# Kernel tuning notes

Hardware: AMD Instinct MI355X
Metric: run time of the kernel (lower is better)

The kernel has to match this reference:

```python
import math
import jax, jax.numpy as jnp
from jax import lax


D_MODEL = 1024
BATCH = 32
SEQ = 256
DEPTH = 4
DEC_BATCH = 2
DEC_SEQ = 4096
PAST_LEN = 256

GRID_W = 64
N_MIXERS = 4
N_MLA = (DEPTH + 3) // 4
N_DIFF = (DEPTH + 2) // 4
N_GQA = (DEPTH + 1) // 4
N_LRU = DEPTH // 4
EPS = 1e-6
ROPE_THETA = 10000.0
Q_BLOCK = 128
FFN_HIDDEN = -(-8 * D_MODEL // (3 * 256)) * 256
MLA_HEADS = 8
MLA_NOPE = 128
MLA_ROPE = 64
MLA_V = 128
MLA_Q_RANK = 384
MLA_KV_RANK = 256
DIFF_HD = 64
DIFF_HEADS = D_MODEL // (2 * DIFF_HD)
GQA_HD = 128
GQA_Q_HEADS = D_MODEL // GQA_HD
GQA_KV_HEADS = 2
D_RNN = D_MODEL
LRU_BLOCKS = 8
LRU_BLK = D_RNN // LRU_BLOCKS
CONV_W = 4
CONV_LEFT = 1
LRU_C = 8.0


def rmsnorm(x, g):
    xf = x.astype(jnp.float32)
    y = xf * lax.rsqrt(jnp.mean(xf * xf, axis=-1, keepdims=True) + EPS)
    return (y * g.astype(jnp.float32)).astype(x.dtype)


def axial_rope(n_tok, rot_dim):
    rows = n_tok // GRID_W
    row = jnp.repeat(jnp.arange(rows), GRID_W).astype(jnp.float32)
    col = jnp.tile(jnp.arange(GRID_W), rows).astype(jnp.float32)
    n_freq = rot_dim // 4
    inv = ROPE_THETA ** (-jnp.arange(n_freq, dtype=jnp.float32) / n_freq)
    ang = jnp.concatenate([row[:, None] * inv, col[:, None] * inv], axis=-1)
    return jnp.cos(ang), jnp.sin(ang)


def apply_rope(x, cos, sin):
    half = x.shape[-1] // 2
    shape = (1, x.shape[1]) + (1,) * (x.ndim - 3) + (half,)
    cos, sin = cos.reshape(shape), sin.reshape(shape)
    xf = x.astype(jnp.float32)
    x1, x2 = xf[..., :half], xf[..., half:]
    return jnp.concatenate([x1 * cos - x2 * sin, x1 * sin + x2 * cos], axis=-1).astype(x.dtype)


def blocked_attention(q, k, v):
    b, s, hq, dq = q.shape
    hkv, dv = k.shape[2], v.shape[-1]
    g = hq // hkv
    nb = s // Q_BLOCK
    scale = dq ** -0.5
    qb = jnp.moveaxis(q.reshape(b, nb, Q_BLOCK, hkv, g, dq), 1, 0)

    def attend(qblk):
        sc = jnp.einsum('bqhgd,bkhd->bhgqk', qblk, k).astype(jnp.float32) * scale
        p = jax.nn.softmax(sc, axis=-1).astype(v.dtype)
        return jnp.einsum('bhgqk,bkhd->bqhgd', p, v)

    o = lax.map(attend, qb)
    return jnp.moveaxis(o, 0, 1).reshape(b, s, hq, dv)


def mla_mixer(h, w_in, g_cq, g_ckv, w_uq, w_ukv, g_qk, w_o, ctx):
    b, s, _ = h.shape
    proj = h @ w_in
    cq = rmsnorm(proj[..., :MLA_Q_RANK], g_cq)
    ckv = rmsnorm(proj[..., MLA_Q_RANK:MLA_Q_RANK + MLA_KV_RANK], g_ckv)
    kr = rmsnorm(proj[..., MLA_Q_RANK + MLA_KV_RANK:], g_qk[1, MLA_NOPE:])
    q = (cq @ w_uq).reshape(b, s, MLA_HEADS, MLA_NOPE + MLA_ROPE)
    q_nope = rmsnorm(q[..., :MLA_NOPE], g_qk[0, :MLA_NOPE])
    q_rope = rmsnorm(q[..., MLA_NOPE:], g_qk[0, MLA_NOPE:])
    keys_ckv, keys_kr = ckv, kr
    if ctx is not None:
        cos, sin = axial_rope(s, MLA_ROPE)
        q_rope = apply_rope(q_rope, cos, sin)
        keys_ckv = jnp.concatenate([ctx[0], ckv], axis=1)
        keys_kr = jnp.concatenate([ctx[1], apply_rope(kr, cos, sin)], axis=1)
    l = keys_ckv.shape[1]
    kv = (keys_ckv @ w_ukv).reshape(b, l, MLA_HEADS, MLA_NOPE + MLA_V)
    k_nope = rmsnorm(kv[..., :MLA_NOPE], g_qk[1, :MLA_NOPE])
    k = jnp.concatenate([k_nope, jnp.broadcast_to(keys_kr[:, :, None, :], (b, l, MLA_HEADS, MLA_ROPE))], axis=-1)
    o = blocked_attention(jnp.concatenate([q_nope, q_rope], axis=-1), k, kv[..., MLA_NOPE:])
    return o.reshape(b, s, MLA_HEADS * MLA_V) @ w_o, (ckv, kr)


def diff_mixer(h, w_in, g_qk, lam, g_sub, w_o, lambda_init, ctx):
    b, s, _ = h.shape
    q, k, v = jnp.split(h @ w_in, 3, axis=-1)
    q = rmsnorm(q.reshape(b, s, DIFF_HEADS, 2, DIFF_HD), g_qk[0])
    k = rmsnorm(k.reshape(b, s, DIFF_HEADS, 2, DIFF_HD), g_qk[1])
    v = v.reshape(b, s, DIFF_HEADS, 2 * DIFF_HD)
    keys, vals = k, v
    if ctx is not None:
        cos, sin = axial_rope(s, DIFF_HD)
        q = apply_rope(q, cos, sin)
        keys = jnp.concatenate([ctx[0], apply_rope(k, cos, sin)], axis=1)
        vals = jnp.concatenate([ctx[1], v], axis=1)
    lam = lam.astype(jnp.float32)
    lam_full = jnp.exp(jnp.sum(lam[0] * lam[1])) - jnp.exp(jnp.sum(lam[2] * lam[3])) + lambda_init
    o1 = blocked_attention(q[:, :, :, 0], keys[:, :, :, 0], vals)
    o2 = blocked_attention(q[:, :, :, 1], keys[:, :, :, 1], vals)
    o = o1.astype(jnp.float32) - lam_full * o2.astype(jnp.float32)
    o = (rmsnorm(o, g_sub) * (1.0 - lambda_init)).astype(h.dtype)
    return o.reshape(b, s, DIFF_HEADS * 2 * DIFF_HD) @ w_o, (k, v)


def gqa_mixer(h, w_in, g_qk, w_o, ctx):
    b, s, _ = h.shape
    nq, nk = GQA_Q_HEADS * GQA_HD, GQA_KV_HEADS * GQA_HD
    proj = h @ w_in
    q = rmsnorm(proj[..., :nq].reshape(b, s, GQA_Q_HEADS, GQA_HD), g_qk[0])
    k = rmsnorm(proj[..., nq:nq + nk].reshape(b, s, GQA_KV_HEADS, GQA_HD), g_qk[1])
    v = proj[..., nq + nk:].reshape(b, s, GQA_KV_HEADS, GQA_HD)
    keys, vals = k, v
    if ctx is not None:
        cos, sin = axial_rope(s, GQA_HD)
        q = apply_rope(q, cos, sin)
        keys = jnp.concatenate([ctx[0], apply_rope(k, cos, sin)], axis=1)
        vals = jnp.concatenate([ctx[1], v], axis=1)
    o = blocked_attention(q, keys, vals)
    return o.reshape(b, s, nq) @ w_o, (k, v)


def centred_conv(x, w, bias):
    s = x.shape[1]
    xp = jnp.pad(x, ((0, 0), (CONV_LEFT, CONV_W - 1 - CONV_LEFT), (0, 0)))
    y = xp[:, 0:s] * w[0]
    for t in range(1, CONV_W):
        y = y + xp[:, t:t + s] * w[t]
    return y + bias


def _linear_combine(e1, e2):
    a1, b1 = e1
    a2, b2 = e2
    return a1 * a2, a2 * b1 + b2


def rglru_scan(x, w_gate, b_gate, lam, h0):
    b, s, _ = x.shape
    xb = x.reshape(b, s, LRU_BLOCKS, LRU_BLK)
    g = jnp.einsum('bsnk,gnkj->gbsnj', xb, w_gate).reshape(2, b, s, D_RNN)
    g = g.astype(jnp.float32) + b_gate.astype(jnp.float32)[:, None, None, :]
    r, i = jax.nn.sigmoid(g[0]), jax.nn.sigmoid(g[1])
    log_a = -LRU_C * r * jax.nn.softplus(-lam.astype(jnp.float32))
    a = jnp.exp(log_a)
    u = jnp.sqrt(-jnp.expm1(2.0 * log_a)) * (i * x.astype(jnp.float32))
    if h0 is not None:
        u = u.at[:, 0].add(a[:, 0] * h0)
    _, hs = lax.associative_scan(_linear_combine, (a, u), axis=1)
    return hs


def lru_mixer(h, w_in, conv_w, conv_b, w_gate, b_gate, lam, w_out, ctx):
    gate_branch, xr = jnp.split(h @ w_in, 2, axis=-1)
    xr = centred_conv(xr, conv_w, conv_b)
    h0f = None if ctx is None else ctx[0][:, 0].astype(jnp.float32)
    h0b = None if ctx is None else ctx[0][:, 1].astype(jnp.float32)
    hf = rglru_scan(xr, w_gate[0], b_gate[0], lam[0], h0f)
    hb = jnp.flip(rglru_scan(jnp.flip(xr, axis=1), w_gate[1], b_gate[1], lam[1], h0b), axis=1)
    y = (hf + hb).astype(h.dtype) * jax.nn.gelu(gate_branch)
    state = jnp.stack([hf[:, -1], hb[:, 0]], axis=1)
    return y @ w_out, (state,)


def swiglu(h, w_in, w_out):
    gte, up = jnp.split(h @ w_in, 2, axis=-1)
    return (jax.nn.silu(gte) * up) @ w_out


def setup_inputs(seed: int = 0) -> dict:
    key = jax.random.key(seed)
    ks = iter(jax.random.split(key, 48))
    D = D_MODEL

    def nrm(shape, scale=1.0):
        return jax.random.normal(next(ks), shape, jnp.float32) * scale

    def gain(shape):
        return 1.0 + nrm(shape, 0.02)

    u = jax.random.uniform(next(ks), (N_LRU, 2, D_RNN), jnp.float32, 0.9, 0.999)
    a0 = u ** (1.0 / LRU_C)
    lru_lambda = jnp.log(a0 / (1.0 - a0))
    return {
        "x_prompt": nrm((BATCH, SEQ, D)),
        "x_sample": nrm((DEC_BATCH, DEC_SEQ, D)),
        "cache_mla_ckv": nrm((DEC_BATCH, N_MLA, PAST_LEN, MLA_KV_RANK)),
        "cache_mla_krope": nrm((DEC_BATCH, N_MLA, PAST_LEN, MLA_ROPE)),
        "cache_diff_k": nrm((DEC_BATCH, N_DIFF, PAST_LEN, DIFF_HEADS, 2, DIFF_HD)),
        "cache_diff_v": nrm((DEC_BATCH, N_DIFF, PAST_LEN, DIFF_HEADS, 2 * DIFF_HD)),
        "cache_gqa_k": nrm((DEC_BATCH, N_GQA, PAST_LEN, GQA_KV_HEADS, GQA_HD)),
        "cache_gqa_v": nrm((DEC_BATCH, N_GQA, PAST_LEN, GQA_KV_HEADS, GQA_HD)),
        "state_lru_h": nrm((DEC_BATCH, N_LRU, 2, D_RNN), 0.5),
        "c": nrm((DEC_BATCH, D)),
        "c_ctx": nrm((D,)),
        "w_mod": nrm((DEPTH, D, 6 * D), 0.5 * D ** -0.5),
        "b_mod": nrm((DEPTH, 6 * D), 0.01),
        "g_norm1": gain((DEPTH, D)),
        "g_norm2": gain((DEPTH, D)),
        "w_ffn_in": nrm((DEPTH, D, 2 * FFN_HIDDEN), D ** -0.5),
        "w_ffn_out": nrm((DEPTH, FFN_HIDDEN, D), FFN_HIDDEN ** -0.5),
        "mla_w_in": nrm((N_MLA, D, MLA_Q_RANK + MLA_KV_RANK + MLA_ROPE), D ** -0.5),
        "mla_g_cq": gain((N_MLA, MLA_Q_RANK)),
        "mla_g_ckv": gain((N_MLA, MLA_KV_RANK)),
        "mla_w_uq": nrm((N_MLA, MLA_Q_RANK, MLA_HEADS * (MLA_NOPE + MLA_ROPE)), MLA_Q_RANK ** -0.5),
        "mla_w_ukv": nrm((N_MLA, MLA_KV_RANK, MLA_HEADS * (MLA_NOPE + MLA_V)), MLA_KV_RANK ** -0.5),
        "mla_g_qk": gain((N_MLA, 2, MLA_NOPE + MLA_ROPE)),
        "mla_w_o": nrm((N_MLA, MLA_HEADS * MLA_V, D), (MLA_HEADS * MLA_V) ** -0.5),
# ... rest of the reference not shown
```

## Files before the change

### kernel.hip

```cpp
#include <hip/hip_runtime.h>
#include <hip/hip_cooperative_groups.h>
#include <cstdio>
namespace cg = cooperative_groups;

typedef unsigned short u16;
typedef unsigned int u32;
using bf16x8 = __attribute__((ext_vector_type(8))) short;
using f32x16 = __attribute__((ext_vector_type(16))) float;
typedef __bf16 v2bf __attribute__((ext_vector_type(2)));
typedef float v2f __attribute__((ext_vector_type(2)));
typedef unsigned int u32x4 __attribute__((ext_vector_type(4)));
typedef float f32x4v __attribute__((ext_vector_type(4)));
#define GAS __attribute__((address_space(1)))
typedef const float GAS* GF;
#define DI __device__ __forceinline__

enum {
  I_XP, I_XS, I_CMLA_CKV, I_CMLA_KR, I_CDIFF_K, I_CDIFF_V, I_CGQA_K, I_CGQA_V, I_ST_LRU, I_C, I_CCTX,
  I_WMOD, I_BMOD, I_GN1, I_GN2, I_WFFN_IN, I_WFFN_OUT,
  I_MLA_WIN, I_MLA_GCQ, I_MLA_GCKV, I_MLA_WUQ, I_MLA_WUKV, I_MLA_GQK, I_MLA_WO,
  I_DIFF_WIN, I_DIFF_GQK, I_DIFF_LAM, I_DIFF_GSUB, I_DIFF_WO,
  I_GQA_WIN, I_GQA_GQK, I_GQA_WO,
  I_LRU_WIN, I_LRU_CONVW, I_LRU_CONVB, I_LRU_WGATE, I_LRU_BGATE, I_LRU_LAM, I_LRU_WOUT, N_IN
};
// ... 318 lines not shown
        float* oc = p.out + O_MLA_CKV;
        float sq[16];
#pragma unroll
        for (int r = 0; r < 16; ++r) sq[r] = 0.f;
#pragma unroll
        for (int nb = 0; nb < 4; ++nb) {
          const int c = (nt - 3) * 128 + nb * 32 + l32; const float gg = g[c];
#pragma unroll
          for (int r = 0; r < 16; ++r) {
            const float v = acc[nb][r]; sq[r] += v * v;
            ca[(ti.kr0 + ROWL(r)) * 256 + c] = f2bf(v * gg);
            if (!ti.smp) oc[(ti.T0 + ROWL(r)) * 256 + c] = v * gg;
          }
        }
#pragma unroll
        for (int r = 0; r < 16; ++r) { float s = hsum32(sq[r]); if (l32 == 0) ssk[(nt - 3) * 16896 + ti.kr0 + ROWL(r)] = s; }
      } else {
        GF g = IN(I_MLA_GQK) + 192 + 128;
        const float g1 = g[l32], g2 = g[32 + l32];
        const float2* rt = WSP(const float2, S_ROPE64);
        u16* kb = WSP(u16, A_KB);
        float* okr = p.out + O_MLA_KR;
#pragma unroll
        for (int r = 0; r < 16; ++r) {
          float a = acc[0][r], b = acc[1][r];
          const float n = rsqrtf(hsum32(a * a + b * b) * (1.f / 64.f) + EPS);
          a *= n * g1; b *= n * g2;
          const int rl = ROWL(r);
          if (!ti.smp) { okr[(ti.T0 + rl) * 64 + l32] = a; okr[(ti.T0 + rl) * 64 + 32 + l32] = b; }
          else { float2 cs = rt[(ti.pos0 + rl) * 32 + l32]; float a2 = a * cs.x - b * cs.y; b = a * cs.y + b * cs.x; a = a2; }
          const u16 ua = f2bf(a), ub = f2bf(b);
#pragma unroll
          for (int h = 0; h < 8; ++h) { kb[(ti.kr0 + rl) * 1536 + h * 192 + 128 + l32] = ua; kb[(ti.kr0 + rl) * 1536 + h * 192 + 160 + l32] = ub; }
        }
      }
    }

    if constexpr (E == E_DIFF_IN) {
      const int sec = nt >> 3, h = nt & 7;
      if (sec < 2) {
        GF g = IN(I_DIFF_GQK) + sec * 64;
        const float g1 = g[l32], g2 = g[32 + l32];
        const float2* rt = WSP(const float2, S_ROPE64);
        u16* dst = sec == 0 ? WSP(u16, A_QB) : WSP(u16, A_KB);
        const int row0 = sec == 0 ? ti.T0 : ti.kr0;
        float* ok = p.out + O_DIFF_K;
#pragma unroll
        for (int pr = 0; pr < 2; ++pr) {
#pragma unroll
          for (int r = 0; r < 16; ++r) {
            float a = acc[2 * pr][r], b = acc[2 * pr + 1][r];
            const float n = rsqrtf(hsum32(a * a + b * b) * (1.f / 64.f) + EPS);
            a *= n * g1; b *= n * g2;
            const int rl = ROWL(r);
            const int c = h * 128 + pr * 64 + l32;
            if (sec == 1 && !ti.smp) { ok[(ti.T0 + rl) * 1024 + c] = a; ok[(ti.T0 + rl) * 1024 + c + 32] = b; }
            if (ti.smp) { float2 cs = rt[(ti.pos0 + rl) * 32 + l32]; float a2 = a * cs.x - b * cs.y; b = a * cs.y + b * cs.x; a = a2; }
            dst[(row0 + rl) * 1024 + c] = f2bf(a);
            dst[(row0 + rl) * 1024 + c + 32] = f2bf(b);
          }
        }
      } else {
        u16* vt = WSP(u16, A_VT);
        float* ov = p.out + O_DIFF_V;
#pragma unroll
        for (int nb = 0; nb < 4; ++nb) {
          const int dv = nb * 32 + l32;
#pragma unroll
          for (int g4 = 0; g4 < 4; ++g4) {
            const int key = (ti.smp ? 256 : 0) + ti.pos0 + rbase + 8 * g4;
            vt_store4(vt, vt_off(ti.smp, ti.b, 8, h, dv, key), acc[nb][4 * g4], acc[nb][4 * g4 + 1], acc[nb][4 * g4 + 2], acc[nb][4 * g4 + 3]);
          }
          if (!ti.smp) {
#pragma unroll
            for (int r = 0; r < 16; ++r) ov[(ti.T0 + ROWL(r)) * 1024 + h * 128 + dv] = acc[nb][r];
          }
        }
      }
    }

    if constexpr (E == E_GQA_IN) {
      if (nt < 10) {
        const bool isq = nt < 8;
        const int h = isq ? nt : nt - 8;
        GF g = IN(I_GQA_GQK) + (isq ? 0 : 128);
        const float2* rt = WSP(const float2, S_ROPE128);
        u16* dst = isq ? WSP(u16, A_QB) : WSP(u16, A_KB);
        const int ld = isq ? 1024 : 256;
        const int row0 = isq ? ti.T0 : ti.kr0;
        float* ok = p.out + O_GQA_K;
        float gg[4];
#pragma unroll
        for (int nb = 0; nb < 4; ++nb) gg[nb] = g[nb * 32 + l32];
#pragma unroll
        for (int r = 0; r < 16; ++r) {
          float v0 = acc[0][r], v1 = acc[1][r], v2 = acc[2][r], v3 = acc[3][r];
          const float n = rsqrtf(hsum32(v0 * v0 + v1 * v1 + v2 * v2 + v3 * v3) * (1.f / 128.f) + EPS);
          v0 *= n * gg[0]; v1 *= n * gg[1]; v2 *= n * gg[2]; v3 *= n * gg[3];
          const int rl = ROWL(r);
          if (!isq && !ti.smp) {
            float* o = ok + (ti.T0 + rl) * 256 + h * 128 + l32;
            o[0] = v0; o[32] = v1; o[64] = v2; o[96] = v3;
          }
          if (ti.smp) {
            const float2 c0 = rt[(ti.pos0 + rl) * 64 + l32], c1 = rt[(ti.pos0 + rl) * 64 + 32 + l32];
            const float a0 = v0 * c0.x - v2 * c0.y, b0 = v0 * c0.y + v2 * c0.x;
            const float a1 = v1 * c1.x - v3 * c1.y, b1 = v1 * c1.y + v3 * c1.x;
            v0 = a0; v2 = b0; v1 = a1; v3 = b1;
          }
          u16* d = dst + (row0 + rl) * ld + h * 128 + l32;
          d[0] = f2bf(v0); d[32] = f2bf(v1); d[64] = f2bf(v2); d[96] = f2bf(v3);
        }
      } else {
        const int h = nt - 10;
        u16* vt = WSP(u16, A_VT);
        float* ov = p.out + O_GQA_V;
#pragma unroll
        for (int nb = 0; nb < 4; ++nb) {
          const int dv = nb * 32 + l32;
#pragma unroll
          for (int g4 = 0; g4 < 4; ++g4) {
            const int key = (ti.smp ? 256 : 0) + ti.pos0 + rbase + 8 * g4;
            vt_store4(vt, vt_off(ti.smp, ti.b, 2, h, dv, key), acc[nb][4 * g4], acc[nb][4 * g4 + 1], acc[nb][4 * g4 + 2], acc[nb][4 * g4 + 3]);
          }
          if (!ti.smp) {
#pragma unroll
            for (int r = 0; r < 16; ++r) ov[(ti.T0 + ROWL(r)) * 256 + h * 128 + dv] = acc[nb][r];
          }
        }
      }
    }
    return;
  }
#undef ROWL
}

template <int E>
DI void gemm_phase(const Params& p, int l, const u16* A, int lda, const u16* Bt, int ldb, int K, int mtiles, int ntiles, char* smem,
                   int bstart = 0, int nblk = 0) {
  const int tid = threadIdx.x, lane = tid & 63, w = tid >> 6, l32 = lane & 31, hh = lane >> 5;
  u16* sm = (u16*)smem;
  const int total = mtiles * ntiles;
  const int nk = K >> 6;
  const int lrow = tid >> 3, lc8 = (tid & 7) * 8;
  if (nblk == 0) nblk = gridDim.x;
  int bid = (int)blockIdx.x - bstart; if (bid < 0) bid += gridDim.x;
  for (int t = bid; t < total; t += nblk) {
    const int g = t / (8 * ntiles); const int rem = t - g * 8 * ntiles; const int gsz = min(8, mtiles - g * 8);
    const int mt = g * 8 + rem % gsz, nt = rem / gsz;
    const int akoff = (E == E_GATE) ? ((nt >> 1) & 7) * 128 : 0;
    const char* Au = (const char*)(A + (size_t)(mt * 128) * lda + akoff);
    const char* Bu = (const char*)(Bt + (size_t)(nt * 128) * ldb);
    const u32 avo = (u32)((lrow * lda + lc8) * 2), bvo = (u32)((lrow * ldb + lc8) * 2);
    const int swz = (l32 >> 2) & 3;
    const u32 g_aoff = (u32)(((tid >> 2) * lda + (((tid & 3) ^ ((tid >> 4) & 3)) * 8)) * 2);
    const u32 g_boff = (u32)(((tid >> 2) * ldb + (((tid & 3) ^ ((tid >> 4) & 3)) * 8)) * 2);
    char* const smb = (char*)sm;
#define G_ISSUE(ST, KT)                                                                                          \
  _Pragma("unroll") for (int i = 0; i < 2; ++i) {                                                                \
    __builtin_amdgcn_global_load_lds((const unsigned*)(Au + (size_t)i * 64 * lda * 2 + (size_t)(KT) * 64 + g_aoff), \
                                     (unsigned*)(smb + (ST) * 16384 + tid * 16 + i * 4096), 16, 0, 0);            \
    __builtin_amdgcn_global_load_lds((const unsigned*)(Bu + (size_t)i * 64 * ldb * 2 + (size_t)(KT) * 64 + g_boff), \
                                     (unsigned*)(smb + (ST) * 16384 + 8192 + tid * 16 + i * 4096), 16, 0, 0);     \
  }
    f32x16 acc[4];
#pragma unroll
    for (int nb = 0; nb < 4; ++nb)
#pragma unroll
      for (int r = 0; r < 16; ++r) acc[nb][r] = 0.f;
    const int nk32 = K >> 5;
    G_ISSUE(0, 0)
    if (nk32 > 1) G_ISSUE(1, 1)
    if (nk32 > 2) G_ISSUE(2, 2)
    for (int kt = 0; kt < nk32; ++kt) {
      const int rem = nk32 - 1 - kt;
      if (rem >= 2) asm volatile("s_waitcnt vmcnt(8)" ::: "memory");
      else if (rem == 1) asm volatile("s_waitcnt vmcnt(4)" ::: "memory");
      else asm volatile("s_waitcnt vmcnt(0)" ::: "memory");
      __builtin_amdgcn_s_barrier();
      if (kt + 3 < nk32) G_ISSUE((kt + 3) & 3, kt + 3)
      const char* st = smb + (kt & 3) * 16384;
      bf16x8 fa0, fb0[4], fa1, fb1[4];
      fa0 = *(const bf16x8*)(st + (w * 32 + l32) * 64 + (((0 + hh) ^ swz) * 16));
#pragma unroll
      for (int nb = 0; nb < 4; ++nb) fb0[nb] = *(const bf16x8*)(st + 8192 + (nb * 32 + l32) * 64 + (((0 + hh) ^ swz) * 16));
      fa1 = *(const bf16x8*)(st + (w * 32 + l32) * 64 + (((2 + hh) ^ swz) * 16));
#pragma unroll
      for (int nb = 0; nb < 4; ++nb) fb1[nb] = *(const bf16x8*)(st + 8192 + (nb * 32 + l32) * 64 + (((2 + hh) ^ swz) * 16));
      __builtin_amdgcn_s_setprio(1);
#pragma unroll
      for (int nb = 0; nb < 4; ++nb) acc[nb] = __builtin_amdgcn_mfma_f32_32x32x16_bf16(fa0, fb0[nb], acc[nb], 0, 0, 0);
#pragma unroll
      for (int nb = 0; nb < 4; ++nb) acc[nb] = __builtin_amdgcn_mfma_f32_32x32x16_bf16(fa1, fb1[nb], acc[nb], 0, 0, 0);
      __builtin_amdgcn_s_setprio(0);
    }
    __builtin_amdgcn_s_barrier();
#undef G_ISSUE
    epilogue<E>(p, l, mt, nt, acc);
  }
}

template <int DQ, int NSUB>
DI void attn_phase(const Params& p, int ldq, int ldk, int HKV, int KVG, float scale, float lam_init, char* smem) {
  constexpr int LDK = DQ + 8;
  constexpr int NKC = DQ / 8;
  constexpr int KCH = (64 * NKC) / 256;
  constexpr int NQF = DQ / 16;
  const int tid = threadIdx.x, lane = tid & 63, w = tid >> 6, l32 = lane & 31, hh = lane >> 5;
  const u16* Q = WSP(const u16, A_QB);
  const u16* Kb = WSP(const u16, A_KB);
  const u16* Vt = WSP(const u16, A_VT);
  u16* O = WSP(u16, A_OB_ATT);
  u16* sK = (u16*)smem;
  u16* sV = sK + 64 * LDK;
  u32* stash = (u32*)(sV + 128 * 72);
  const float sc2 = scale * 1.4426950408889634f;
  const int perm = (l32 & ~12) | ((l32 & 8) >> 1) | ((l32 & 4) << 1);
  const int NH = 8;
  const int n_s = NH * 2 * 32, n_c = NH * 32 * 2;
  for (int it = blockIdx.x; it < n_s + n_c; it += gridDim.x) {
    bool smp; int b, h, qt;
    if (it < n_s) { smp = true; qt = it & 31; h = (it >> 5) & 7; b = it >> 8; }
    else { int u = it - n_s; smp = false; qt = u & 1; h = (u >> 1) & 7; b = u >> 4; }
    const int T0 = (smp ? 8192 + b * 4096 : b * 256) + qt * 128;
    const int KR0 = smp ? 8192 + b * 4352 : b * 256;
    const int nkeys = smp ? 4352 : 256;
    const int ntile = nkeys >> 6;
    const int vh = h / KVG;
    const u16* vbase = Vt + vt_off(smp, b, HKV, vh, 0, 0);
#pragma unroll 1
    for (int sub = 0; sub < NSUB; ++sub) {
      const int qoff = (DQ == 192) ? h * 192 : (NSUB == 2 ? h * 128 + sub * 64 : h * 128);
      const int koff = (DQ == 192) ? h * 192 : (NSUB == 2 ? h * 128 + sub * 64 : vh * 128);
      bf16x8 qf[NQF];
      {
        const u16* qp = Q + (size_t)(T0 + w * 32 + l32) * ldq + qoff + hh * 8;
#pragma unroll
        for (int kk = 0; kk < NQF; ++kk) qf[kk] = *(const bf16x8*)(qp + kk * 16);
      }
      f32x16 oacc[4];
#pragma unroll
      for (int db = 0; db < 4; ++db)
#pragma unroll
        for (int r = 0; r < 16; ++r) oacc[db][r] = 0.f;
      float mrun = -1e30f, lsum = 0.f;
      u32x4 rk[KCH], rv[4];
      constexpr int NP16 = (DQ >= 128) ? 4 : 0;
      constexpr int NP8 = (DQ == 128) ? 0 : 2;
      constexpr int C8 = (DQ == 192) ? 128 : 0;
      const u32 kvo16 = (u32)(((tid >> 4) * ldk + (tid & 15) * 8) * 2);
      const u32 kvo8 = (u32)(((tid >> 3) * ldk + (tid & 7) * 8 + C8) * 2);
      const u32 vvo = (u32)(((tid >> 3) * nkeys + (tid & 7) * 8) * 2);
      u16* const lk16 = sK + (tid >> 4) * LDK + (tid & 15) * 8;
      u16* const lk8 = sK + (tid >> 3) * LDK + (tid & 7) * 8 + C8;
      u16* const lv = sV + (tid >> 3) * 72 + (tid & 7) * 8;
      const char* kuni = (const char*)(Kb + (size_t)KR0 * ldk + koff);
      const char* vuni = (const char*)vbase;
#define ATT_LOAD(jj)                                                                                              \
  {                                                                                                               \
    const char* ku = kuni + (size_t)(jj) * 64 * ldk * 2;                                                          \
    _Pragma("unroll") for (int i = 0; i < NP16; ++i) rk[i] = *(const u32x4*)(ku + (size_t)i * 16 * ldk * 2 + kvo16); \
    _Pragma("unroll") for (int i = 0; i < NP8; ++i) rk[NP16 + i] = *(const u32x4*)(ku + (size_t)i * 32 * ldk * 2 + kvo8); \
    const char* vu = vuni + (size_t)(jj) * 128;                                                                   \
    _Pragma("unroll") for (int i = 0; i < 4; ++i) rv[i] = *(const u32x4*)(vu + (size_t)i * 32 * nkeys * 2 + vvo);  \
  }
      ATT_LOAD(0)
      for (int j = 0; j < ntile; ++j) {
        __syncthreads();
#pragma unroll
        for (int i = 0; i < NP16; ++i) *(u32x4*)(lk16 + i * 16 * LDK) = rk[i];
#pragma unroll
        for (int i = 0; i < NP8; ++i) *(u32x4*)(lk8 + i * 32 * LDK) = rk[NP16 + i];
#pragma unroll
        for (int i = 0; i < 4; ++i) *(u32x4*)(lv + i * 32 * 72) = rv[i];
        __syncthreads();
        if (j + 1 < ntile) ATT_LOAD(j + 1)
#pragma unroll(DQ == 192 ? 1 : 2)
        for (int mb = 0; mb < 2; ++mb) {
          f32x16 sacc;
#pragma unroll
          for (int r = 0; r < 16; ++r) sacc[r] = 0.f;
#pragma unroll
          for (int kk = 0; kk < NQF; ++kk) {
            const bf16x8 a = *(const bf16x8*)(sK + (mb * 32 + perm) * LDK + kk * 16 + hh * 8);
            sacc = __builtin_amdgcn_mfma_f32_32x32x16_bf16(a, qf[kk], sacc, 0, 0, 0);
          }
          float tmax = sacc[0];
#pragma unroll
          for (int r = 1; r < 16; ++r) tmax = fmaxf(tmax, sacc[r]);
          tmax = fmaxf(tmax, __shfl_xor(tmax, 32)) * sc2;
          if (__any(tmax > mrun)) {
            const float mnew = fmaxf(mrun, tmax);
            const float alpha = __builtin_amdgcn_exp2f(mrun - mnew);
            mrun = mnew;
            lsum *= alpha;
#pragma unroll
            for (int db = 0; db < 4; ++db)
#pragma unroll
              for (int r = 0; r < 16; ++r) oacc[db][r] *= alpha;
          }
          v2f psv = {0.f, 0.f};
          const v2f scv = {sc2, sc2}, mv = {mrun, mrun};
#pragma unroll
          for (int r2 = 0; r2 < 8; ++r2) {
            v2f x = {sacc[2 * r2], sacc[2 * r2 + 1]};
            x = x * scv - mv;
            v2f e = {__builtin_amdgcn_exp2f(x.x), __builtin_amdgcn_exp2f(x.y)};
            sacc[2 * r2] = e.x; sacc[2 * r2 + 1] = e.y;
            psv += e;
          }
          lsum += psv.x + psv.y;
#pragma unroll
          for (int s2 = 0; s2 < 2; ++s2) {
            u32x4 pk;
            pk.x = pack2(sacc[8 * s2 + 0], sacc[8 * s2 + 1]); pk.y = pack2(sacc[8 * s2 + 2], sacc[8 * s2 + 3]);
            pk.z = pack2(sacc[8 * s2 + 4], sacc[8 * s2 + 5]); pk.w = pack2(sacc[8 * s2 + 6], sacc[8 * s2 + 7]);
            const bf16x8 pf = __builtin_bit_cast(bf16x8, pk);
#pragma unroll
            for (int db = 0; db < 4; ++db) {
              const bf16x8 a = *(const bf16x8*)(sV + (db * 32 + l32) * 72 + (2 * mb + s2) * 16 + hh * 8);
              oacc[db] = __builtin_amdgcn_mfma_f32_32x32x16_bf16(a, pf, oacc[db], 0, 0, 0);
            }
          }
        }
      }
      lsum += __shfl_xor(lsum, 32);
      const float inv = 1.f / lsum;
      if (NSUB == 2 && sub == 0) {
#pragma unroll
        for (int db = 0; db < 4; ++db)
#pragma unroll
          for (int r2 = 0; r2 < 8; ++r2) stash[((w * 4 + db) * 8 + r2) * 64 + lane] = pack2(oacc[db][2 * r2] * inv, oacc[db][2 * r2 + 1] * inv);
      } else if (NSUB == 2) {
        float lamf;
        {
          GF lm = IN(I_DIFF_LAM);
          const float a = wsum64(lm[lane] * lm[64 + lane]), b = wsum64(lm[128 + lane] * lm[192 + lane]);
          lamf = (__expf(a) - __expf(b) + lam_init) * inv;
        }
        float s = 0.f;
#pragma unroll
        for (int db = 0; db < 4; ++db) {
#pragma unroll
          for (int r2 = 0; r2 < 8; ++r2) {
            const u32 sv = stash[((w * 4 + db) * 8 + r2) * 64 + lane];
            const float v0 = bflo(sv) - lamf * oacc[db][2 * r2], v1 = bfhi(sv) - lamf * oacc[db][2 * r2 + 1];
            s += v0 * v0 + v1 * v1;
          }
          __builtin_amdgcn_sched_barrier(0);
        }
// ... 120 lines not shown
      float s, c; sincosf(ang, &s, &c); r64[i] = make_float2(c, s);
    }
    float2* r128 = WSP(float2, S_ROPE128);
    for (int i = gtid; i < 4096 * 64; i += gsz) {
      const int pos = i >> 6, j = i & 63;
      const float inv = powf(10000.f, -(float)(j & 31) / 32.f);
      const float ang = (float)(j < 32 ? (pos >> 6) : (pos & 63)) * inv;
      float s, c; sincosf(ang, &s, &c); r128[i] = make_float2(c, s);
    }
  }
  {
    u16* ca = WSP(u16, A_CKVA);
    GF src = IN(I_CMLA_CKV);
    for (int i = gtid; i < 2 * 256 * 256; i += gsz) {
      const int c = i & 255, s = (i >> 8) & 255, b = i >> 16;
      ca[(8192 + b * 4352 + s) * 256 + c] = f2bf(src[i]);
    }
  }
  int rot = 384;
  convert_T(IN(I_MLA_WIN), WSP(u16, W_MLA_IN), 1024, 768, [](int k, int n) { return n < 704 ? k * 704 + n : -1; }, smem, rot);
  convert_T(IN(I_MLA_WUQ), WSP(u16, W_MLA_UQ), 384, 1536,
            [](int k, int n) { return n < 1024 ? k * 1536 + (n >> 7) * 192 + (n & 127) : k * 1536 + ((n - 1024) >> 6) * 192 + 128 + (n & 63); }, smem, rot);
  convert_T(IN(I_MLA_WUKV), WSP(u16, W_MLA_UKV), 256, 2048, [](int k, int n) { return k * 2048 + n; }, smem, rot);
  convert_T(IN(I_MLA_WO), WSP(u16, W_MLA_O), 1024, 1024, [](int k, int n) { return k * 1024 + n; }, smem, rot);
  convert_T(IN(I_DIFF_WIN), WSP(u16, W_DIFF_IN), 1024, 3072, [](int k, int n) { return k * 3072 + n; }, smem, rot);
  convert_T(IN(I_DIFF_WO), WSP(u16, W_DIFF_O), 1024, 1024, [](int k, int n) { return k * 1024 + n; }, smem, rot);
  convert_T(IN(I_GQA_WIN), WSP(u16, W_GQA_IN), 1024, 1536, [](int k, int n) { return k * 1536 + n; }, smem, rot);
  convert_T(IN(I_GQA_WO), WSP(u16, W_GQA_O), 1024, 1024, [](int k, int n) { return k * 1024 + n; }, smem, rot);
  convert_T(IN(I_LRU_WIN), WSP(u16, W_LRU_IN), 1024, 2048, [](int k, int n) { return k * 2048 + n; }, smem, rot);
  convert_T(IN(I_LRU_WGATE), WSP(u16, W_LRU_GATE), 128, 4096,
            [](int k, int n) {
              const int T = n >> 7, wq = n & 127, g = wq >> 6, jj = (T & 1) * 64 + (wq & 63), blk = (T >> 1) & 7, d = T >> 4;
              return (((d * 2 + g) * 8 + blk) * 128 + k) * 128 + jj;
            }, smem, rot);
  convert_T(IN(I_LRU_WOUT), WSP(u16, W_LRU_OUT), 1024, 1024, [](int k, int n) { return k * 1024 + n; }, smem, rot);
  for (int l = 0; l < 4; ++l) {
    convert_T(IN(I_WFFN_IN) + (size_t)l * 1024 * 5632, WSP(u16, W_FFN_IN) + (size_t)l * 5632 * 1024, 1024, 5632,
              [](int k, int n) { const int T = n >> 7, wq = n & 127; return k * 5632 + (wq >> 6) * 2816 + T * 64 + (wq & 63); }, smem, rot);
    convert_T(IN(I_WFFN_OUT) + (size_t)l * 2816 * 1024, WSP(u16, W_FFN_OUT) + (size_t)l * 1024 * 2816, 2816, 1024,
              [](int k, int n) { return k * 1024 + n; }, smem, rot);
  }
}

DI void shw_one(const Params& p, const u16* Wt, int N, int stride, const float* shift  , float* dst) {
  const int lane = threadIdx.x & 63;
  const int gw = blockIdx.x * 4 + (threadIdx.x >> 6), nw = gridDim.x * 4;
  float s0[16], s1[16], s2[16];
#pragma unroll
  for (int i = 0; i < 16; ++i) { s0[i] = shift[lane * 16 + i]; s1[i] = shift[6144 + lane * 16 + i]; s2[i] = shift[12288 + lane * 16 + i]; }
  for (int n = gw; n < N; n += nw) {
    const uint4 w0 = *(const uint4*)(Wt + (size_t)n * 1024 + lane * 16);
    const uint4 w1 = *(const uint4*)(Wt + (size_t)n * 1024 + lane * 16 + 8);
    const u32 wv[8] = {w0.x, w0.y, w0.z, w0.w, w1.x, w1.y, w1.z, w1.w};
    float a0 = 0.f, a1 = 0.f, a2 = 0.f;
#pragma unroll
    for (int i = 0; i < 8; ++i) {
      const float lo = bflo(wv[i]), hi = bfhi(wv[i]);
      a0 += lo * s0[2 * i] + hi * s0[2 * i + 1]; a1 += lo * s1[2 * i] + hi * s1[2 * i + 1]; a2 += lo * s2[2 * i] + hi * s2[2 * i + 1];
    }
    a0 = wsum64(a0); a1 = wsum64(a1); a2 = wsum64(a2);
    if (lane == 0) { dst[n] = a0; dst[stride + n] = a1; dst[2 * stride + n] = a2; }
  }
}

DI void phase1(const Params& p) {
  const int lane = threadIdx.x & 63;
  const int gw = blockIdx.x * 4 + (threadIdx.x >> 6), nw = gridDim.x * 4;
  for (int T = gw; T < 16384; T += nw) {
    GF xs = T < 8192 ? IN(I_XP) + (size_t)T * 1024 : IN(I_XS) + (size_t)(T - 8192) * 1024;
    const int cr = T < 8192 ? 0 : 1 + ((T - 8192) >> 12);
    const float* sc = MODP(0, cr, 1);
    GF gn = IN(I_GN1);
    float ss = 0.f;
#pragma unroll
    for (int i = 0; i < 4; ++i) {
      const int c = lane * 4 + 256 * i;
      const f32x4v v = *(const GAS f32x4v*)(xs + c);
      const float4 s4 = *(const float4*)(sc + c);
      const f32x4v g4 = *(const GAS f32x4v*)(gn + c);
      ss += v.x * v.x + v.y * v.y + v.z * v.z + v.w * v.w;
      *(f32x4v*)(p.out + (size_t)T * 1024 + c) = v;
      uint2 o; o.x = pack2(v.x * g4.x * (1.f + s4.x), v.y * g4.y * (1.f + s4.y)); o.y = pack2(v.z * g4.z * (1.f + s4.z), v.w * g4.w * (1.f + s4.w));
      *(uint2*)(WSP(u16, A_XG) + (size_t)T * 1024 + c) = o;
    }
    ss = wsum64(ss);
    if (lane < 8) WSP(float, S_ROWSS)[lane * 16384 + T] = lane == 0 ? ss : 0.f;
  }
  shw_one(p, WSP(const u16, W_MLA_IN), 768, 3072, MODP(0, 0, 0), WSP(float, S_SHW_MIX) + 0 * 3 * 3072);
  shw_one(p, WSP(const u16, W_DIFF_IN), 3072, 3072, MODP(1, 0, 0), WSP(float, S_SHW_MIX) + 1 * 3 * 3072);
  shw_one(p, WSP(const u16, W_GQA_IN), 1536, 3072, MODP(2, 0, 0), WSP(float, S_SHW_MIX) + 2 * 3 * 3072);
  shw_one(p, WSP(const u16, W_LRU_IN), 2048, 3072, MODP(3, 0, 0), WSP(float, S_SHW_MIX) + 3 * 3 * 3072);
  for (int l = 0; l < 4; ++l)
    shw_one(p, WSP(const u16, W_FFN_IN) + (size_t)l * 5632 * 1024, 5632, 5632, MODP(l, 0, 3), WSP(float, S_SHW_FFN) + l * 3 * 5632);
}

DI void cache_prep_mla(const Params& p) {
  const int gtid = blockIdx.x * 256 + threadIdx.x, gsz = gridDim.x * 256;
  u16* kb = WSP(u16, A_KB);
  GF src = IN(I_CMLA_KR);
  for (int i = gtid; i < 2 * 256 * 64 * 8; i += gsz) {
    const int j = i & 63, h = (i >> 6) & 7, s = (i >> 9) & 255, b = i >> 17;
    kb[(8192 + b * 4352 + s) * 1536 + h * 192 + 128 + j] = f2bf(src[(b * 256 + s) * 64 + j]);
  }
}
DI void cache_prep_kv(const Params& p, GF ck, GF cv, int ldk, int HKV) {
  const int gtid = blockIdx.x * 256 + threadIdx.x, gsz = gridDim.x * 256;
  u16* kb = WSP(u16, A_KB);
  u16* vt = WSP(u16, A_VT);
  const int nk = 2 * 256 * ldk;
  for (int i = gtid; i < nk; i += gsz) {
    const int c = i % ldk, s = (i / ldk) & 255, b = i / (ldk * 256);
    kb[(8192 + b * 4352 + s) * ldk + c] = f2bf(ck[i]);
  }
  const int nv = 2 * 256 * HKV * 128;
  for (int i = gtid; i < nv; i += gsz) {
    const int dv = i & 127, h = (i >> 7) % HKV, s = (i / (128 * HKV)) & 255, b = i / (128 * HKV * 256);
    vt[vt_off(true, b, HKV, h, dv, s)] = f2bf(cv[i]);
  }
}

DI void lru_conv(const Params& p) {
  const int gtid = blockIdx.x * 256 + threadIdx.x, gsz = gridDim.x * 256;
  const u16* xw = WSP(const u16, A_XRRAW);
  u16* xr = WSP(u16, A_XR);
  GF cw = IN(I_LRU_CONVW);
  GF cb = IN(I_LRU_CONVB);
  for (int i = gtid; i < 16384 * 128; i += gsz) {
    const int T = i >> 7, c0 = (i & 127) * 8;
    int pos, S;
    if (T < 8192) { pos = T & 255; S = 256; } else { pos = (T - 8192) & 4095; S = 4096; }
    float y[8];
#pragma unroll
    for (int q = 0; q < 8; ++q) y[q] = cb[c0 + q];
#pragma unroll
    for (int t = 0; t < 4; ++t) {
      const int pp = pos + t - 1;
      if (pp >= 0 && pp < S) {
        const uint4 v = *(const uint4*)(xw + (size_t)(T + t - 1) * 1024 + c0);
        const f32x4v w0 = *(const GAS f32x4v*)(cw + t * 1024 + c0), w1 = *(const GAS f32x4v*)(cw + t * 1024 + c0 + 4);
        y[0] += bflo(v.x) * w0.x; y[1] += bfhi(v.x) * w0.y; y[2] += bflo(v.y) * w0.z; y[3] += bfhi(v.y) * w0.w;
        y[4] += bflo(v.z) * w1.x; y[5] += bfhi(v.z) * w1.y; y[6] += bflo(v.w) * w1.z; y[7] += bfhi(v.w) * w1.w;
      }
    }
    uint4 o; o.x = pack2(y[0], y[1]); o.y = pack2(y[2], y[3]); o.z = pack2(y[4], y[5]); o.w = pack2(y[6], y[7]);
    *(uint4*)(xr + (size_t)T * 1024 + c0) = o;
  }
}

DI void lru_summ(const Params& p) {
  const u16* la = WSP(const u16, A_LA);
  const u16* uu = WSP(const u16, A_U);
  float* P = WSP(float, S_SUMM);
  float* H = P + 2 * 256 * 1024;
  for (int it = blockIdx.x; it < 2048; it += gridDim.x) {
    const int d = it >> 10, c = (it >> 2) & 255, j = (it & 3) * 256 + threadIdx.x;
    const size_t base = (size_t)d * 16384 * 1024 + (size_t)(c * 64) * 1024 + j;
    float h = 0.f, sl = 0.f;
#pragma unroll 8
    for (int t = 0; t < 64; ++t) {
      const int tt = d == 0 ? t : 63 - t;
      const float lg = bf2f(la[base + tt * 1024]);
      h = __expf(lg) * h + bf2f(uu[base + tt * 1024]);
      sl += lg;
    }
    P[(d * 256 + c) * 1024 + j] = __expf(sl);
    H[(d * 256 + c) * 1024 + j] = h;
  }
}

DI void lru_final(const Params& p, char* smem) {
  float* hfs = (float*)smem;
  const u16* la = WSP(const u16, A_LA);
  const u16* uu = WSP(const u16, A_U);
  u16* ob = WSP(u16, A_OB_LRU);
  const float* P = WSP(const float, S_SUMM);
  const float* H = P + 2 * 256 * 1024;
  for (int it = blockIdx.x; it < 1024; it += gridDim.x) {
    const int c = it >> 2, j = (it & 3) * 256 + threadIdx.x;
    int first, last, b; bool smp = c >= 128;
    if (smp) { b = (c - 128) >> 6; first = 128 + b * 64; last = first + 63; } else { b = c >> 2; first = b * 4; last = first + 3; }
    float hf = smp ? IN(I_ST_LRU)[(b * 2 + 0) * 1024 + j] : 0.f;
    for (int cc = first; cc < c; ++cc) hf = P[cc * 1024 + j] * hf + H[cc * 1024 + j];
    float hb = smp ? IN(I_ST_LRU)[(b * 2 + 1) * 1024 + j] : 0.f;
    for (int cc = last; cc > c; --cc) hb = P[(256 + cc) * 1024 + j] * hb + H[(256 + cc) * 1024 + j];
    const size_t base = (size_t)(c * 64) * 1024 + j;
    const size_t dstr = (size_t)16384 * 1024;
#pragma unroll 8
    for (int t = 0; t < 64; ++t) {
      hf = __expf(bf2f(la[base + t * 1024])) * hf + bf2f(uu[base + t * 1024]);
      hfs[t * 256 + threadIdx.x] = hf;
    }
    if (!smp && c == last) p.out[O_LRU + (b * 2 + 0) * 1024 + j] = hf;
#pragma unroll 8
    for (int t = 63; t >= 0; --t) {
      hb = __expf(bf2f(la[dstr + base + t * 1024])) * hb + bf2f(uu[dstr + base + t * 1024]);
      const float y = (hfs[t * 256 + threadIdx.x] + hb) * bf2f(ob[base + t * 1024]);
      ob[base + t * 1024] = f2bf(y);
    }
    if (!smp && c == first) p.out[O_LRU + (b * 2 + 1) * 1024 + j] = hb;
  }
}

DI void mla_prenorm(const Params& p) {
  const int lane = threadIdx.x & 63;
  const int gw = blockIdx.x * 4 + (threadIdx.x >> 6), nw = gridDim.x * 4;
  const float* ssk = WSP(const float, S_SS_CKV);
  const float* ssq = WSP(const float, S_SS_CQ);
  u16* ca = WSP(u16, A_CKVA);
  u16* cq = WSP(u16, A_CQ);
  float* oc = p.out + O_MLA_CKV;
  for (int row = gw; row < 16896; row += nw) {
    const float rs = rsqrtf((ssk[row] + ssk[16896 + row]) * (1.f / 256.f) + EPS);
    uint2 v = *(uint2*)(ca + (size_t)row * 256 + lane * 4);
    v.x = pack2(bflo(v.x) * rs, bfhi(v.x) * rs); v.y = pack2(bflo(v.y) * rs, bfhi(v.y) * rs);
    *(uint2*)(ca + (size_t)row * 256 + lane * 4) = v;
    if (row < 8192) {
      float4 o = *(float4*)(oc + (size_t)row * 256 + lane * 4);
      o.x *= rs; o.y *= rs; o.z *= rs; o.w *= rs;
      *(float4*)(oc + (size_t)row * 256 + lane * 4) = o;
    }
  }
  for (int T = gw; T < 16384; T += nw) {
    const float rs = rsqrtf((ssq[T] + ssq[16384 + T] + ssq[32768 + T]) * (1.f / 384.f) + EPS);
#pragma unroll
    for (int i = 0; i < 3; ++i) {
      u32* q = (u32*)(cq + (size_t)T * 384) + lane + 64 * i;
      const u32 v = *q;
      *q = pack2(bflo(v) * rs, bfhi(v) * rs);
    }
  }
}

DI void phase_release() {
  asm volatile("s_waitcnt vmcnt(0)" ::: "memory");
  __syncthreads();
  if (threadIdx.x == 0) { __builtin_amdgcn_fence(__ATOMIC_RELEASE, "agent"); asm volatile("s_waitcnt vmcnt(0)" ::: "memory"); }
  __syncthreads();
}
DI void phase_acquire() {
  if (threadIdx.x == 0) { __builtin_amdgcn_fence(__ATOMIC_ACQUIRE, "agent"); asm volatile("s_waitcnt vmcnt(0)" ::: "memory"); }
  __syncthreads();
}
constexpr int N_PHASES = 27;

__global__ void __launch_bounds__(256, 2) mega(KArgs ka) {
  extern __shared__ __attribute__((aligned(16))) char smem[];
  cg::grid_group grid = cg::this_grid();
  if (threadIdx.x < N_IN) ((const float**)(smem + SMEM_TAB))[threadIdx.x] = ka.in[threadIdx.x];
  __syncthreads();
  Params p; p.tab = smem + SMEM_TAB; p.out = ka.out; p.ws = ka.ws;
  const int ph0 = ka.ph0, ph1 = ka.ph1;
#define PH(k, ...)                                  \
  if ((k) >= ph0 && (k) < ph1) { __VA_ARGS__; }     \
  if ((k) >= ph0 && (k) + 1 < ph1) { asm volatile("s_waitcnt vmcnt(0)" ::: "memory"); grid.sync(); }
#define FFN_PHASES(k, l)                                                                                                                        \
  PH(k, gemm_phase<E_FFN_IN>(p, l, WSP(const u16, A_XG), 1024, WSP(const u16, W_FFN_IN) + (size_t)(l) * 5632 * 1024, 1024, 1024, 128, 44, smem)) \
  PH((k) + 1, gemm_phase<E_RES_FFN>(p, l, WSP(const u16, A_HB), 2816, WSP(const u16, W_FFN_OUT) + (size_t)(l) * 1024 * 2816, 2816, 2816, 128, 8, smem))

  PH(0, phase0(p, smem))
  PH(1, phase1(p))
  PH(2, gemm_phase<E_MLA_IN>(p, 0, WSP(const u16, A_XG), 1024, WSP(const u16, W_MLA_IN), 1024, 1024, 128, 6, smem); cache_prep_mla(p))
  PH(3, mla_prenorm(p))
  PH(4, gemm_phase<E_MLA_Q>(p, 0, WSP(const u16, A_CQ), 384, WSP(const u16, W_MLA_UQ), 384, 384, 128, 12, smem);
        gemm_phase<E_MLA_KV>(p, 0, WSP(const u16, A_CKVA), 256, WSP(const u16, W_MLA_UKV), 256, 256, 132, 16, smem))
  PH(5, attn_phase<192, 1>(p, 1536, 1536, 8, 1, 0.07216878364870323f, 0.f, smem))
  PH(6, gemm_phase<E_RES_MIX>(p, 0, WSP(const u16, A_OB_ATT), 1024, WSP(const u16, W_MLA_O), 1024, 1024, 128, 8, smem))
  FFN_PHASES(7, 0)
  PH(9, gemm_phase<E_DIFF_IN>(p, 1, WSP(const u16, A_XG), 1024, WSP(const u16, W_DIFF_IN), 1024, 1024, 128, 24, smem);
        cache_prep_kv(p, IN(I_CDIFF_K), IN(I_CDIFF_V), 1024, 8))
  PH(10, attn_phase<64, 2>(p, 1024, 1024, 8, 1, 0.125f, 0.3555090675f, smem))
  PH(11, gemm_phase<E_RES_MIX>(p, 1, WSP(const u16, A_OB_ATT), 1024, WSP(const u16, W_DIFF_O), 1024, 1024, 128, 8, smem))
  FFN_PHASES(12, 1)
  PH(14, gemm_phase<E_GQA_IN>(p, 2, WSP(const u16, A_XG), 1024, WSP(const u16, W_GQA_IN), 1024, 1024, 128, 12, smem);
         cache_prep_kv(p, IN(I_CGQA_K), IN(I_CGQA_V), 256, 2))
  PH(15, attn_phase<128, 1>(p, 1024, 256, 2, 4, 0.08838834764831845f, 0.f, smem))
  PH(16, gemm_phase<E_RES_MIX>(p, 2, WSP(const u16, A_OB_ATT), 1024, WSP(const u16, W_GQA_O), 1024, 1024, 128, 8, smem))
  FFN_PHASES(17, 2)
  PH(19, gemm_phase<E_LRU_IN>(p, 3, WSP(const u16, A_XG), 1024, WSP(const u16, W_LRU_IN), 1024, 1024, 128, 16, smem))
  PH(20, lru_conv(p))
  PH(21, gemm_phase<E_GATE>(p, 3, WSP(const u16, A_XR), 1024, WSP(const u16, W_LRU_GATE), 128, 128, 128, 32, smem))
  PH(22, lru_summ(p))
  PH(23, lru_final(p, smem))
  PH(24, gemm_phase<E_RES_MIX>(p, 3, WSP(const u16, A_OB_LRU), 1024, WSP(const u16, W_LRU_OUT), 1024, 1024, 128, 8, smem))
  FFN_PHASES(25, 3)
}

extern "C" void kernel_launch(void* const* d_in, const int* in_sizes, int n_in, void* d_out, int out_size, void* d_ws, size_t ws_size,
                              hipStream_t stream) {
  static int grid_blocks = 0;
  if (!grid_blocks) {
    int dev = 0, cus = 0, per_cu = 0;
    hipGetDevice(&dev);
    hipDeviceGetAttribute(&cus, hipDeviceAttributeMultiprocessorCount, dev);
    hipFuncSetAttribute((const void*)mega, hipFuncAttributeMaxDynamicSharedMemorySize, SMEM_BYTES);
    hipOccupancyMaxActiveBlocksPerMultiprocessor(&per_cu, mega, 256, SMEM_BYTES);
    if (per_cu > 2) per_cu = 2;
    grid_blocks = cus * per_cu;
  }
  if (ws_size < WS_NEED || n_in < N_IN) { fprintf(stderr, "workspace too small: %zu < %zu\n", ws_size, (size_t)WS_NEED); return; }
  KArgs p{};
  for (int i = 0; i < N_IN; ++i) p.in[i] = (const float*)d_in[i];
  p.out = (float*)d_out;
  p.ws = (char*)d_ws;
  p.ph0 = 0; p.ph1 = N_PHASES;
#ifdef MULTI_LAUNCH
  p.ph0 = -1; p.ph1 = 0;
  hipLaunchKernelGGL(mega, dim3(grid_blocks), dim3(256), SMEM_BYTES, stream, p);
  for (int ph = 0; ph < N_PHASES; ++ph) {
    p.ph0 = ph; p.ph1 = ph + 1;
    hipLaunchKernelGGL(mega, dim3(grid_blocks), dim3(256), SMEM_BYTES, stream, p);
  }
#else
  void* args[] = {&p};
  hipError_t e = hipLaunchCooperativeKernel((void*)mega, dim3(grid_blocks), dim3(256), args, SMEM_BYTES, stream);
  if (e != hipSuccess) fprintf(stderr, "cooperative launch failed: %s (grid %d)\n", hipGetErrorString(e), grid_blocks);
#endif
}
```

Baseline: 5.369 ms.

## Restructure GEMM mainloop to double-buffered 64-wide K tiles; vectorize LRU scans

The GEMM main loop moves from a four-stage ring of 32-wide K slices with fine vmcnt waits to a two-buffer scheme with 64-wide K tiles. It adds a new 8-way XOR swizzle and interleaves the LDS fragment loads with MFMA groups, separated by sched_barrier. The LRU summary and final scans now handle two channels per thread with 32-bit loads, and the forward state stash in LDS is kept as packed bf16. The aim is fewer barriers per K, better load/MMA overlap and wider memory accesses. The costs are less prefetch depth (full vmcnt(0) waits), doubled LDS per tile, fewer LRU work items, and rounding the stashed forward state to bf16, which changes precision.

```diff
diff --git a/kernel.hip b/kernel.hip
--- a/kernel.hip
+++ b/kernel.hip
@@ -494,50 +494,61 @@
     const char* Au = (const char*)(A + (size_t)(mt * 128) * lda + akoff);
     const char* Bu = (const char*)(Bt + (size_t)(nt * 128) * ldb);
     const u32 avo = (u32)((lrow * lda + lc8) * 2), bvo = (u32)((lrow * ldb + lc8) * 2);
-    const int swz = (l32 >> 2) & 3;
-    const u32 g_aoff = (u32)(((tid >> 2) * lda + (((tid & 3) ^ ((tid >> 4) & 3)) * 8)) * 2);
-    const u32 g_boff = (u32)(((tid >> 2) * ldb + (((tid & 3) ^ ((tid >> 4) & 3)) * 8)) * 2);
-    char* const smb = (char*)sm;
-#define G_ISSUE(ST, KT)                                                                                          \
-  _Pragma("unroll") for (int i = 0; i < 2; ++i) {                                                                \
-    __builtin_amdgcn_global_load_lds((const unsigned*)(Au + (size_t)i * 64 * lda * 2 + (size_t)(KT) * 64 + g_aoff), \
-                                     (unsigned*)(smb + (ST) * 16384 + tid * 16 + i * 4096), 16, 0, 0);            \
-    __builtin_amdgcn_global_load_lds((const unsigned*)(Bu + (size_t)i * 64 * ldb * 2 + (size_t)(KT) * 64 + g_boff), \
-                                     (unsigned*)(smb + (ST) * 16384 + 8192 + tid * 16 + i * 4096), 16, 0, 0);     \
+    const int swz = (l32 >> 1) & 7;
+    const u32 g_aoff = (u32)((lrow * lda + (((tid & 7) ^ ((lrow >> 1) & 7)) * 8)) * 2);
+    const u32 g_boff = (u32)((lrow * ldb + (((tid & 7) ^ ((lrow >> 1) & 7)) * 8)) * 2);
+#define G_ISSUE(BUF, KT)                                                                                       \
+  _Pragma("unroll") for (int i = 0; i < 4; ++i) {                                                              \
+    __builtin_amdgcn_global_load_lds((const unsigned*)(Au + (size_t)i * 32 * lda * 2 + (size_t)(KT) * 128 + g_aoff), \
+                                     (unsigned*)((char*)sm + (BUF) * 32768 + tid * 16 + i * 4096), 16, 0, 0);   \
+    __builtin_amdgcn_global_load_lds((const unsigned*)(Bu + (size_t)i * 32 * ldb * 2 + (size_t)(KT) * 128 + g_boff), \
+                                     (unsigned*)((char*)sm + (BUF) * 32768 + 16384 + tid * 16 + i * 4096), 16, 0, 0); \
+  }
+#define G_FRAGS(FA, FB, BUF, KS)                                                                               \
+  FA = *(const bf16x8*)((const char*)sm + (BUF) * 32768 + (w * 32 + l32) * 128 + ((((KS) * 2 + hh) ^ swz) * 16)); \
+  _Pragma("unroll") for (int nb = 0; nb < 4; ++nb)                                                             \
+    FB[nb] = *(const bf16x8*)((const char*)sm + (BUF) * 32768 + 16384 + (nb * 32 + l32) * 128 + ((((KS) * 2 + hh) ^ swz) * 16));
+#define G_MMA(FA, FB)                                                                                          \
+  __builtin_amdgcn_s_setprio(1);                                                                               \
+  _Pragma("unroll") for (int nb = 0; nb < 4; ++nb) acc[nb] = __builtin_amdgcn_mfma_f32_32x32x16_bf16(FA, FB[nb], acc[nb], 0, 0, 0); \
+  __builtin_amdgcn_s_setprio(0);
+#define G_COMPUTE(BUF)                                                                                         \
+  {                                                                                                            \
+    bf16x8 fa0, fb0[4], fa1, fb1[4];                                                                           \
+    G_FRAGS(fa0, fb0, BUF, 0)                                                                                  \
+    G_FRAGS(fa1, fb1, BUF, 1)                                                                                  \
+    __builtin_amdgcn_sched_barrier(0);                                                                         \
+    G_MMA(fa0, fb0)                                                                                            \
+    G_FRAGS(fa0, fb0, BUF, 2)                                                                                  \
+    __builtin_amdgcn_sched_barrier(0);                                                                         \
+    G_MMA(fa1, fb1)                                                                                            \
+    G_FRAGS(fa1, fb1, BUF, 3)                                                                                  \
+    __builtin_amdgcn_sched_barrier(0);                                                                         \
+    G_MMA(fa0, fb0)                                                                                            \
+    __builtin_amdgcn_sched_barrier(0);                                                                         \
+    G_MMA(fa1, fb1)                                                                                            \
   }
     f32x16 acc[4];
 #pragma unroll
     for (int nb = 0; nb < 4; ++nb)
 #pragma unroll
       for (int r = 0; r < 16; ++r) acc[nb][r] = 0.f;
-    const int nk32 = K >> 5;
     G_ISSUE(0, 0)
-    if (nk32 > 1) G_ISSUE(1, 1)
-    if (nk32 > 2) G_ISSUE(2, 2)
-    for (int kt = 0; kt < nk32; ++kt) {
-      const int rem = nk32 - 1 - kt;
-      if (rem >= 2) asm volatile("s_waitcnt vmcnt(8)" ::: "memory");
-      else if (rem == 1) asm volatile("s_waitcnt vmcnt(4)" ::: "memory");
-      else asm volatile("s_waitcnt vmcnt(0)" ::: "memory");
-      __builtin_amdgcn_s_barrier();
-      if (kt + 3 < nk32) G_ISSUE((kt + 3) & 3, kt + 3)
-      const char* st = smb + (kt & 3) * 16384;
-      bf16x8 fa0, fb0[4], fa1, fb1[4];
-      fa0 = *(const bf16x8*)(st + (w * 32 + l32) * 64 + (((0 + hh) ^ swz) * 16));
-#pragma unroll
-      for (int nb = 0; nb < 4; ++nb) fb0[nb] = *(const bf16x8*)(st + 8192 + (nb * 32 + l32) * 64 + (((0 + hh) ^ swz) * 16));
-      fa1 = *(const bf16x8*)(st + (w * 32 + l32) * 64 + (((2 + hh) ^ swz) * 16));
-#pragma unroll
-      for (int nb = 0; nb < 4; ++nb) fb1[nb] = *(const bf16x8*)(st + 8192 + (nb * 32 + l32) * 64 + (((2 + hh) ^ swz) * 16));
-      __builtin_amdgcn_s_setprio(1);
-#pragma unroll
-      for (int nb = 0; nb < 4; ++nb) acc[nb] = __builtin_amdgcn_mfma_f32_32x32x16_bf16(fa0, fb0[nb], acc[nb], 0, 0, 0);
-#pragma unroll
-      for (int nb = 0; nb < 4; ++nb) acc[nb] = __builtin_amdgcn_mfma_f32_32x32x16_bf16(fa1, fb1[nb], acc[nb], 0, 0, 0);
-      __builtin_amdgcn_s_setprio(0);
-    }
-    __builtin_amdgcn_s_barrier();
+    for (int kt = 0; kt < nk; kt += 2) {
+      asm volatile("s_waitcnt vmcnt(0)" ::: "memory");
+      __syncthreads();
+      G_ISSUE(1, kt + 1)
+      G_COMPUTE(0)
+      asm volatile("s_waitcnt vmcnt(0)" ::: "memory");
+      __syncthreads();
+      if (kt + 2 < nk) G_ISSUE(0, kt + 2)
+      G_COMPUTE(1)
+    }
+    __syncthreads();
 #undef G_ISSUE
+#undef G_COMPUTE
+#undef G_FRAGS
+#undef G_MMA
     epilogue<E>(p, l, mt, nt, acc);
   }
 }
@@ -964,52 +975,65 @@
   const u16* uu = WSP(const u16, A_U);
   float* P = WSP(float, S_SUMM);
   float* H = P + 2 * 256 * 1024;
-  for (int it = blockIdx.x; it < 2048; it += gridDim.x) {
-    const int d = it >> 10, c = (it >> 2) & 255, j = (it & 3) * 256 + threadIdx.x;
+  for (int it = blockIdx.x; it < 1024; it += gridDim.x) {
+    const int d = it >> 9, c = (it >> 1) & 255, j = ((it & 1) * 256 + threadIdx.x) * 2;
     const size_t base = (size_t)d * 16384 * 1024 + (size_t)(c * 64) * 1024 + j;
-    float h = 0.f, sl = 0.f;
+    float h0 = 0.f, h1 = 0.f, s0 = 0.f, s1 = 0.f;
 #pragma unroll 8
     for (int t = 0; t < 64; ++t) {
       const int tt = d == 0 ? t : 63 - t;
-      const float lg = bf2f(la[base + tt * 1024]);
-      h = __expf(lg) * h + bf2f(uu[base + tt * 1024]);
-      sl += lg;
-    }
-    P[(d * 256 + c) * 1024 + j] = __expf(sl);
-    H[(d * 256 + c) * 1024 + j] = h;
+      const u32 lv = *(const u32*)(la + base + tt * 1024), uv = *(const u32*)(uu + base + tt * 1024);
+      const float l0 = bflo(lv), l1 = bfhi(lv);
+      h0 = __expf(l0) * h0 + bflo(uv); h1 = __expf(l1) * h1 + bfhi(uv);
+      s0 += l0; s1 += l1;
+    }
+    *(float2*)(P + (d * 256 + c) * 1024 + j) = make_float2(__expf(s0), __expf(s1));
+    *(float2*)(H + (d * 256 + c) * 1024 + j) = make_float2(h0, h1);
   }
 }
 
 DI void lru_final(const Params& p, char* smem) {
-  float* hfs = (float*)smem;
+  u32* hfs = (u32*)smem;
   const u16* la = WSP(const u16, A_LA);
   const u16* uu = WSP(const u16, A_U);
   u16* ob = WSP(u16, A_OB_LRU);
   const float* P = WSP(const float, S_SUMM);
   const float* H = P + 2 * 256 * 1024;
-  for (int it = blockIdx.x; it < 1024; it += gridDim.x) {
-    const int c = it >> 2, j = (it & 3) * 256 + threadIdx.x;
+  for (int it = blockIdx.x; it < 512; it += gridDim.x) {
+    const int c = it >> 1, j = ((it & 1) * 256 + threadIdx.x) * 2;
     int first, last, b; bool smp = c >= 128;
     if (smp) { b = (c - 128) >> 6; first = 128 + b * 64; last = first + 63; } else { b = c >> 2; first = b * 4; last = first + 3; }
-    float hf = smp ? IN(I_ST_LRU)[(b * 2 + 0) * 1024 + j] : 0.f;
-    for (int cc = first; cc < c; ++cc) hf = P[cc * 1024 + j] * hf + H[cc * 1024 + j];
-    float hb = smp ? IN(I_ST_LRU)[(b * 2 + 1) * 1024 + j] : 0.f;
-    for (int cc = last; cc > c; --cc) hb = P[(256 + cc) * 1024 + j] * hb + H[(256 + cc) * 1024 + j];
+    float hf0 = 0.f, hf1 = 0.f, hb0 = 0.f, hb1 = 0.f;
+    if (smp) {
+      GF st = IN(I_ST_LRU);
+      hf0 = st[(b * 2 + 0) * 1024 + j]; hf1 = st[(b * 2 + 0) * 1024 + j + 1];
+      hb0 = st[(b * 2 + 1) * 1024 + j]; hb1 = st[(b * 2 + 1) * 1024 + j + 1];
+    }
+    for (int cc = first; cc < c; ++cc) {
+      const float2 pv = *(const float2*)(P + cc * 1024 + j), hv = *(const float2*)(H + cc * 1024 + j);
+      hf0 = pv.x * hf0 + hv.x; hf1 = pv.y * hf1 + hv.y;
+    }
+    for (int cc = last; cc > c; --cc) {
+      const float2 pv = *(const float2*)(P + (256 + cc) * 1024 + j), hv = *(const float2*)(H + (256 + cc) * 1024 + j);
+      hb0 = pv.x * hb0 + hv.x; hb1 = pv.y * hb1 + hv.y;
+    }
     const size_t base = (size_t)(c * 64) * 1024 + j;
     const size_t dstr = (size_t)16384 * 1024;
 #pragma unroll 8
     for (int t = 0; t < 64; ++t) {
-      hf = __expf(bf2f(la[base + t * 1024])) * hf + bf2f(uu[base + t * 1024]);
-      hfs[t * 256 + threadIdx.x] = hf;
-    }
-    if (!smp && c == last) p.out[O_LRU + (b * 2 + 0) * 1024 + j] = hf;
+      const u32 lv = *(const u32*)(la + base + t * 1024), uv = *(const u32*)(uu + base + t * 1024);
+      hf0 = __expf(bflo(lv)) * hf0 + bflo(uv); hf1 = __expf(bfhi(lv)) * hf1 + bfhi(uv);
+      hfs[t * 256 + threadIdx.x] = pack2(hf0, hf1);
+    }
+    if (!smp && c == last) *(float2*)(p.out + O_LRU + (b * 2 + 0) * 1024 + j) = make_float2(hf0, hf1);
 #pragma unroll 8
     for (int t = 63; t >= 0; --t) {
-      hb = __expf(bf2f(la[dstr + base + t * 1024])) * hb + bf2f(uu[dstr + base + t * 1024]);
-      const float y = (hfs[t * 256 + threadIdx.x] + hb) * bf2f(ob[base + t * 1024]);
-      ob[base + t * 1024] = f2bf(y);
-    }
-    if (!smp && c == first) p.out[O_LRU + (b * 2 + 1) * 1024 + j] = hb;
+      const u32 lv = *(const u32*)(la + dstr + base + t * 1024), uv = *(const u32*)(uu + dstr + base + t * 1024);
+      hb0 = __expf(bflo(lv)) * hb0 + bflo(uv); hb1 = __expf(bfhi(lv)) * hb1 + bfhi(uv);
+      const u32 fv = hfs[t * 256 + threadIdx.x], gv = *(const u32*)(ob + base + t * 1024);
+      *(u32*)(ob + base + t * 1024) = pack2((bflo(fv) + hb0) * bflo(gv), (bfhi(fv) + hb1) * bfhi(gv));
+    }
+    if (!smp && c == first) *(float2*)(p.out + O_LRU + (b * 2 + 1) * 1024 + j) = make_float2(hb0, hb1);
   }
 }
 
```

Measured after the change: 5.073 ms. 1.06x faster.
